# Performance work log

Hardware: AMD Instinct MI355X
Metric: run time of the kernel (lower is better)

The kernel has to match this reference:

```python
import math
import jax
import jax.numpy as jnp
from jax import lax
import numpy as np

D_MODEL = 1024
BATCH = 2
SEQ = 8192
DEPTH = 4

GRID_W = 64
CTX_LEN = 256
N_MIXERS = 3
N_ATTN_LAYERS = (DEPTH + 2) // N_MIXERS
N_RET_LAYERS = (DEPTH + 1) // N_MIXERS
N_SSM_LAYERS = DEPTH // N_MIXERS
DA_HEADS = 8
DA_HEAD_DIM = D_MODEL // (2 * DA_HEADS)
QUERY_BLOCK = 128
RET_HEADS = 4
RET_KEY_DIM = D_MODEL // RET_HEADS
RET_VAL_DIM = 2 * D_MODEL // RET_HEADS
RET_CHUNK = 128
SSM_GROUP = 16
SSM_GROUPS = D_MODEL // SSM_GROUP
SSM_STATE = 64
DT_MIN = 0.001
DT_MAX = 0.1
FFN_HIDDEN = -(-8 * D_MODEL // (3 * 256)) * 256
ROPE_THETA = 10000.0
NORM_EPS = 1e-6


def rmsnorm(x, gain):
    xf = x.astype(jnp.float32)
    y = xf * lax.rsqrt(jnp.mean(xf * xf, axis=-1, keepdims=True) + NORM_EPS)
    return (y * gain.astype(jnp.float32)).astype(x.dtype)


def modulate(h, shift, scale):
    return h * (1.0 + scale) + shift


def axial_rope_tables(rows, head_dim):
    quarter = head_dim // 4
    freqs = ROPE_THETA ** (-jnp.arange(quarter, dtype=jnp.float32) / quarter)
    row = jnp.repeat(jnp.arange(rows, dtype=jnp.float32), GRID_W)
    col = jnp.tile(jnp.arange(GRID_W, dtype=jnp.float32), rows)
    ang_r = row[:, None] * freqs
    ang_c = col[:, None] * freqs
    ang = jnp.concatenate([ang_r, ang_r, ang_c, ang_c], axis=-1)
    return jnp.cos(ang), jnp.sin(ang)


def apply_rope(x, cos, sin):
    q4 = x.shape[-1] // 4
    xr = x.reshape(x.shape[:-1] + (2, 2, q4))
    rot = jnp.stack([-xr[..., 1, :], xr[..., 0, :]], axis=-2).reshape(x.shape)
    return x * cos.astype(x.dtype) + rot * sin.astype(x.dtype)


def swiglu(h, w_gate, w_up, w_down):
    return (jax.nn.silu(h @ w_gate) * (h @ w_up)) @ w_down


def diff_softmax_attend(q, k, v, lam):
    s = jnp.einsum('bhiqd,bhikd->bhiqk', q, k, preferred_element_type=jnp.float32)
    p = jax.nn.softmax(s, axis=-1)
    a = p[:, :, 0] - lam * p[:, :, 1]
    return jnp.einsum('bhqk,bhkv->bhqv', a.astype(v.dtype), v, preferred_element_type=jnp.float32)


def diff_attention(hc, hx, w_in, w_out, lam_vec, subln, lam_init, cos, sin, ctx_out):
    bsz, seq, _ = hx.shape
    scale = DA_HEAD_DIM ** -0.5

    def project(h):
        p = h @ w_in
        n = h.shape[1]
        q = p[..., :D_MODEL].reshape(bsz, n, DA_HEADS, 2, DA_HEAD_DIM).transpose(0, 2, 3, 1, 4)
        k = p[..., D_MODEL:2 * D_MODEL].reshape(bsz, n, DA_HEADS, 2, DA_HEAD_DIM).transpose(0, 2, 3, 1, 4)
        v = p[..., 2 * D_MODEL:].reshape(bsz, n, DA_HEADS, 2 * DA_HEAD_DIM).transpose(0, 2, 1, 3)
        return q * scale, k, v

    qc, kc, vc = project(hc)
    qx, kx, vx = project(hx)
    qx = apply_rope(qx, cos, sin)
    kx = apply_rope(kx, cos, sin)
    lv = lam_vec.astype(jnp.float32)
    lam = jnp.exp(jnp.sum(lv[0] * lv[1])) - jnp.exp(jnp.sum(lv[2] * lv[3])) + lam_init

    k_all = jnp.concatenate([kc, kx], axis=3)
    v_all = jnp.concatenate([vc, vx], axis=2)
    nb = seq // QUERY_BLOCK
    qb = jnp.moveaxis(qx.reshape(bsz, DA_HEADS, 2, nb, QUERY_BLOCK, DA_HEAD_DIM), 3, 0)
    ox = lax.map(lambda q: diff_softmax_attend(q, k_all, v_all, lam), qb)
    ox = jnp.moveaxis(ox, 0, 2).reshape(bsz, DA_HEADS, seq, 2 * DA_HEAD_DIM)

    def finish(o):
        n = o.shape[2]
        o = rmsnorm(o, subln) * (1.0 - lam_init)
        return o.transpose(0, 2, 1, 3).reshape(bsz, n, D_MODEL).astype(hx.dtype) @ w_out

    yx = finish(ox)
    yc = finish(diff_softmax_attend(qc, kc, vc, lam)) if ctx_out else None
    return yc, yx


def retention_chunked(q, k, v, log_g, r0):
    bsz, nh, t, _ = q.shape
    dv = v.shape[-1]
    n = t // RET_CHUNK
    idx = jnp.arange(RET_CHUNK, dtype=jnp.float32)
    diff = idx[:, None] - idx[None, :]
    inner_decay = jnp.where(diff >= 0, jnp.exp(log_g[:, None, None] * jnp.maximum(diff, 0.0)), 0.0)
    q_decay = jnp.exp(log_g[:, None] * (idx + 1.0))[..., None]
    k_decay = jnp.exp(log_g[:, None] * (RET_CHUNK - 1.0 - idx))[..., None]
    chunk_decay = jnp.exp(log_g * RET_CHUNK)[:, None, None]

    def to_chunks(z):
        return jnp.moveaxis(z.astype(jnp.float32).reshape(bsz, nh, n, RET_CHUNK, z.shape[-1]), 2, 0)

    def step(r, qkv):
        qc, kc, vc = qkv
        s = jnp.einsum('bhqd,bhkd->bhqk', qc, kc) * inner_decay
        inner = jnp.einsum('bhqk,bhkv->bhqv', s, vc)
        cross = jnp.einsum('bhqd,bhdv->bhqv', qc * q_decay, r)
        r_new = chunk_decay * r + jnp.einsum('bhkd,bhkv->bhdv', kc * k_decay, vc)
        return r_new, inner + cross

    r_fin, out = lax.scan(step, r0, (to_chunks(q), to_chunks(k), to_chunks(v)))
    return jnp.moveaxis(out, 0, 2).reshape(bsz, nh, t, dv), r_fin


def retention(hc, hx, w_in, w_out, decay_logit, cos, sin, ctx_out):
    bsz = hx.shape[0]

    def project(h):
        p = h @ w_in
        n = h.shape[1]
        def heads(z, dh):
            return z.reshape(bsz, n, RET_HEADS, dh).transpose(0, 2, 1, 3)
        q = heads(p[..., :D_MODEL], RET_KEY_DIM)
        k = heads(p[..., D_MODEL:2 * D_MODEL], RET_KEY_DIM) * (RET_KEY_DIM ** -0.5)
        v = heads(p[..., 2 * D_MODEL:4 * D_MODEL], RET_VAL_DIM)
        g = p[..., 4 * D_MODEL:]
        return q, k, v, g

    qc, kc, vc, gc = project(hc)
    qx, kx, vx, gx = project(hx)
    qx = apply_rope(qx, cos, sin)
    kx = apply_rope(kx, cos, sin)
    log_g = jax.nn.log_sigmoid(decay_logit.astype(jnp.float32))
    zero = jnp.zeros((bsz, RET_HEADS, RET_KEY_DIM, RET_VAL_DIM), jnp.float32)

    def flip(z):
        return jnp.flip(z, axis=2)

    oc_f, rc_f = retention_chunked(qc, kc, vc, log_g[0], zero)
    oc_b, rc_b = retention_chunked(flip(qc), flip(kc), flip(vc), log_g[1], zero)
    ox_f, _ = retention_chunked(qx, kx, vx, log_g[0], rc_f)
    ox_b, _ = retention_chunked(flip(qx), flip(kx), flip(vx), log_g[1], rc_b)

    def finish(o, g):
        n = o.shape[2]
        o = o * lax.rsqrt(jnp.mean(o * o, axis=-1, keepdims=True) + NORM_EPS)
        o = o.transpose(0, 2, 1, 3).reshape(bsz, n, RET_HEADS * RET_VAL_DIM).astype(g.dtype)
        return (jax.nn.silu(g) * o) @ w_out

    yx = finish(ox_f + flip(ox_b), gx)
    yc = finish(oc_f + flip(oc_b), gc) if ctx_out else None
    return yc, yx


def ssm_combine(e1, e2):
    a1, b1 = e1
    a2, b2 = e2
    return a1 * a2, a2 * b1 + b2


def ssm_direction(u, lam_bar, b_bar, c_mat, h0, reverse):
    start, end = (-1, 0) if reverse else (0, -1)
    bu = jnp.einsum('btgh,gph->btgp', u, b_bar)
    bu = bu.at[:, start].add(lam_bar * h0)
    a = jnp.broadcast_to(lam_bar, bu.shape)
    _, h = lax.associative_scan(ssm_combine, (a, bu), axis=1, reverse=reverse)
    y = jnp.einsum('btgp,ghp->btgh', h, c_mat).real
    return y, h[:, end]


def s5_mixer(hc, hx, lam_re, lam_im, log_dt, b_re, b_im, c_re, c_im, d_skip, w_glu, ctx_out):
    f32 = jnp.float32
    lam = lax.complex(lam_re.astype(f32), lam_im.astype(f32))
    lam_bar = jnp.exp(lam * jnp.exp(log_dt.astype(f32))[..., None])
    b_bar = ((lam_bar - 1.0) / lam)[..., None] * lax.complex(b_re.astype(f32), b_im.astype(f32))
    c_mat = lax.complex(c_re.astype(f32), c_im.astype(f32))

    def to_groups(h):
        return h.astype(f32).reshape(h.shape[0], h.shape[1], SSM_GROUPS, SSM_GROUP).astype(jnp.complex64)

    u_c, u_x = to_groups(hc), to_groups(hx)
    h0 = jnp.zeros((hx.shape[0], SSM_GROUPS, SSM_STATE), jnp.complex64)
    yc_f, st_f = ssm_direction(u_c, lam_bar[0], b_bar[0], c_mat[0], h0, False)
    yc_b, st_b = ssm_direction(u_c, lam_bar[1], b_bar[1], c_mat[1], h0, True)
    yx_f, _ = ssm_direction(u_x, lam_bar[0], b_bar[0], c_mat[0], st_f, False)
    yx_b, _ = ssm_direction(u_x, lam_bar[1], b_bar[1], c_mat[1], st_b, True)

    def finish(h, y):
        y = y.reshape(h.shape) + d_skip.astype(f32) * h.astype(f32)
        g = jax.nn.gelu(y).astype(h.dtype)
        return (g @ w_glu[:, :D_MODEL]) * jax.nn.sigmoid(g @ w_glu[:, D_MODEL:])

    yx = finish(hx, yx_f + yx_b)
    yc = finish(hc, yc_f + yc_b) if ctx_out else None
    return yc, yx


def setup_inputs(seed: int = 0) -> dict:
    key = jax.random.key(seed)
    ks = jax.random.split(key, 32)
    f32 = jnp.float32
    D = D_MODEL

    def nrm(k, shape, s):
        return jax.random.normal(k, shape, f32) * s

    gamma0 = 1.0 - 2.0 ** (-5.0 - np.arange(RET_HEADS))
    logit0 = jnp.asarray(np.log(gamma0 / (1.0 - gamma0)).astype(np.float32))
    return {
        'x': nrm(ks[0], (BATCH, SEQ, D), 1.0),
        'c': nrm(ks[1], (BATCH, D), 1.0),
        'ctx': nrm(ks[2], (BATCH, CTX_LEN, D), 1.0),
        'c_ctx': nrm(ks[3], (D,), 1.0),
        'mod_w': nrm(ks[4], (DEPTH, D, 6 * D), 0.5 * D ** -0.5),
        'mod_b': nrm(ks[5], (DEPTH, 6 * D), 0.02),
        'norm_g': 1.0 + nrm(ks[6], (DEPTH, 4, D), 0.02),
        'attn_w_in': nrm(ks[7], (N_ATTN_LAYERS, D, 3 * D), D ** -0.5),
        'attn_w_out': nrm(ks[8], (N_ATTN_LAYERS, D, D), D ** -0.5),
        'attn_lambda': nrm(ks[9], (N_ATTN_LAYERS, 4, DA_HEAD_DIM), 0.1),
        'attn_subln': 1.0 + nrm(ks[10], (N_ATTN_LAYERS, 2 * DA_HEAD_DIM), 0.02),
        'ret_w_in': nrm(ks[11], (N_RET_LAYERS, D, 6 * D), D ** -0.5),
        'ret_w_out': nrm(ks[12], (N_RET_LAYERS, 2 * D, D), (2 * D) ** -0.5),
        'ret_decay_logit': logit0 + nrm(ks[13], (N_RET_LAYERS, 2, RET_HEADS), 0.1),
        'ssm_lambda_re': -0.5 + nrm(ks[14], (N_SSM_LAYERS, 2, SSM_GROUPS, SSM_STATE), 0.01),
        'ssm_lambda_im': math.pi * jnp.arange(SSM_STATE, dtype=f32) + nrm(ks[15], (N_SSM_LAYERS, 2, SSM_GROUPS, SSM_STATE), 0.01),
        'ssm_log_dt': jax.random.uniform(ks[16], (N_SSM_LAYERS, 2, SSM_GROUPS), f32, math.log(DT_MIN), math.log(DT_MAX)),
        'ssm_b_re': nrm(ks[17], (N_SSM_LAYERS, 2, SSM_GROUPS, SSM_STATE, SSM_GROUP), (2 * SSM_GROUP) ** -0.5),
        'ssm_b_im': nrm(ks[18], (N_SSM_LAYERS, 2, SSM_GROUPS, SSM_STATE, SSM_GROUP), (2 * SSM_GROUP) ** -0.5),
        'ssm_c_re': nrm(ks[19], (N_SSM_LAYERS, 2, SSM_GROUPS, SSM_GROUP, SSM_STATE), SSM_STATE ** -0.5),
        'ssm_c_im': nrm(ks[20], (N_SSM_LAYERS, 2, SSM_GROUPS, SSM_GROUP, SSM_STATE), SSM_STATE ** -0.5),
# ... rest of the reference not shown
```

## Files before the change

### kernel.hip

```cpp
#include <hip/hip_runtime.h>
#include <hip/hip_cooperative_groups.h>
#include <cstdint>
#include <cstdio>
namespace cg = cooperative_groups;

typedef unsigned short bf16;
typedef short bf16x8 __attribute__((ext_vector_type(8)));
typedef short s16x4 __attribute__((ext_vector_type(4)));
typedef float f32x2 __attribute__((ext_vector_type(2)));
typedef float f32x4 __attribute__((ext_vector_type(4)));
typedef float f32x16 __attribute__((ext_vector_type(16)));
typedef unsigned u32x2 __attribute__((ext_vector_type(2)));
typedef unsigned u32x4 __attribute__((ext_vector_type(4)));
typedef __bf16 bf16x2_t __attribute__((ext_vector_type(2)));
#define LAS __attribute__((address_space(3)))
typedef LAS unsigned char* ldsp;
typedef const LAS unsigned char* cldsp;

constexpr int D = 1024, SEQ = 8192, CTX = 256, ML = 16384, MT = 16896, FF = 2816;
constexpr float EPS = 1e-6f;
constexpr float LOG2E = 1.4426950408889634f;

constexpr size_t MiB = 1u << 20;
constexpr size_t WS_MOD = 0;
// ... 380 lines not shown
};
struct EpiRetIn {
    static constexpr bool PERM = false, AFTER_DRAIN = false;
    bf16* O; const float* rope;
    __device__ __forceinline__ void operator()(const acc_t& acc, const pg8::Unit& u, int wr, int wc, int fr, int fq) const {
        const int row0 = u.pm * 256 + wr * 64 + fr, part = u.pn >> 2;
        const bool lat = u.pm < 64;
        const float sc = (part == 1) ? 0.0625f : 1.f;
#pragma unroll
        for (int ai = 0; ai < 2; ++ai)
#pragma unroll
            for (int m = 0; m < 4; ++m) {
                const int row = row0 + ai * 128 + m * 16;
                bf16* rowp = O + (size_t)row * 4096 + u.pn * 256 + wc * 32 + 4 * fq;
                const int s = row & 8191;
#pragma unroll
                for (int bj = 0; bj < 2; ++bj) {
                    const f32x4 x0 = acc[ai][bj][m][0], x1 = acc[ai][bj][m][1];
                    f32x4 o0, o1;
                    if (part < 2) {
                        f32x4 cs0 = {1.f, 0.f, 1.f, 0.f}, cs1 = {1.f, 0.f, 1.f, 0.f};
                        if (lat) {
                            const int pos = bj ? (s & 63) : (s >> 6);
                            const f32x4* tp = (const f32x4*)(rope + (size_t)(pos * 64 + 16 * wc + 4 * fq) * 2);
                            cs0 = tp[0]; cs1 = tp[1];
                        }
                        const float c[4] = {cs0[0], cs0[2], cs1[0], cs1[2]}, sn[4] = {cs0[1], cs0[3], cs1[1], cs1[3]};
#pragma unroll
                        for (int e = 0; e < 4; ++e) { o0[e] = (x0[e] * c[e] - x1[e] * sn[e]) * sc; o1[e] = (x1[e] * c[e] + x0[e] * sn[e]) * sc; }
                    } else { o0 = x0; o1 = x1; }
                    u32x2 w0, w1; w0.x = pk2(o0[0], o0[1]); w0.y = pk2(o0[2], o0[3]); w1.x = pk2(o1[0], o1[1]); w1.y = pk2(o1[2], o1[3]);
                    *(u32x2*)(rowp + bj * 128) = w0; *(u32x2*)(rowp + bj * 128 + 16) = w1;
                }
            }
    }
};

template <class Epi> __device__ __forceinline__ void run_gemm(ldsp lds, const bf16* A, const bf16* Bt, int Mrows, int N, int K, const Epi& E) {
    pg8::Gemm g{A, Bt, Mrows, N, K}; pg8::StaticOrder S; S.init(Mrows, N, (int)gridDim.x, (int)blockIdx.x);
    pg8::gemm_phase<Epi, pg8::StaticOrder, true, true>(lds, g, S, E);
}

__device__ __forceinline__ int dest_row(int mode, int half, int c) {
    if (mode == 1) return 32 * (c >> 4) + 16 * half + (c & 15);
    if (mode == 2 && c < 2048) { const int cl = c & 255, seg = cl >> 7, hf = (cl >> 6) & 1, j = cl & 63; return (c - cl) + 32 * (seg * 4 + (j >> 4)) + 16 * hf + (j & 15); }
    return c;
}
__device__ __forceinline__ void conv_w(const float* __restrict__ W, int ldw, int K, int ncols, bf16* __restrict__ WT, int mode, int half, ldsp lds, int gw, int ngw, int lane, int wave) {
    LAS float* scr = (LAS float*)(lds + wave * 16384);
    const int nblk = ncols / 32, nitems = (K / 64) * nblk;
    for (int it = gw; it < nitems; it += ngw) {
        const int kb = it / nblk, nb = it % nblk, k0 = 64 * kb, n0 = 32 * nb;
#pragma unroll 8
        for (int i = 0; i < 32; ++i) { const int kk = 2 * i + (lane >> 5); scr[kk * 33 + (lane & 31)] = __builtin_nontemporal_load(&W[(size_t)(k0 + kk) * ldw + n0 + (lane & 31)]); }
        asm volatile("s_waitcnt lgkmcnt(0)" ::: "memory");
        const int c = lane & 7;
#pragma unroll
        for (int j = 0; j < 4; ++j) {
            const int n = (lane >> 3) + 8 * j; const LAS float* s = scr + (8 * c) * 33 + n;
            u32x4 o; o.x = pk2(s[0 * 33], s[1 * 33]); o.y = pk2(s[2 * 33], s[3 * 33]); o.z = pk2(s[4 * 33], s[5 * 33]); o.w = pk2(s[6 * 33], s[7 * 33]);
            *(u32x4*)(WT + (size_t)dest_row(mode, half, n0 + n) * K + k0 + 8 * c) = o;
        }
        asm volatile("s_waitcnt lgkmcnt(0)" ::: "memory");
    }
}

struct Params { const float* in[26]; float* out; unsigned char* ws; int ph_lo, ph_hi; };
enum { I_X = 0, I_C, I_CTX, I_CCTX, I_MODW, I_MODB, I_NORMG, I_AWIN, I_AWOUT, I_ALAM, I_ASUBLN, I_RWIN, I_RWOUT, I_RDECAY, I_SLRE, I_SLIM, I_SLOGDT,
       I_SBRE, I_SBIM, I_SCRE, I_SCIM, I_SD, I_SWGLU, I_FWG, I_FWU, I_FWD };

__device__ __forceinline__ void conv_layer(const Params& p, int l, ldsp lds, int gw, int ngw, int lane, int wave) {
    bf16* Wb = (bf16*)(p.ws + WS_W);
    const int kind = l % 3, j = l / 3;
    if (kind == 0) {
        conv_w(p.in[I_AWIN] + (size_t)j * D * 3072, 3072, D, 3072, Wb + W_IN, 0, 0, lds, gw, ngw, lane, wave);
        conv_w(p.in[I_AWOUT] + (size_t)j * D * D, D, D, D, Wb + W_OUT, 0, 0, lds, gw, ngw, lane, wave);
    } else if (kind == 1) {
        conv_w(p.in[I_RWIN], 6144, D, 4096, Wb + W_IN, 2, 0, lds, gw, ngw, lane, wave);
        conv_w(p.in[I_RWIN] + 4096, 6144, D, 2048, Wb + W_G, 0, 0, lds, gw, ngw, lane, wave);
        conv_w(p.in[I_RWOUT], D, 2048, D, Wb + W_OUT, 0, 0, lds, gw, ngw, lane, wave);
    } else {
        conv_w(p.in[I_SWGLU], 2048, D, 1024, Wb + W_OUT, 1, 0, lds, gw, ngw, lane, wave);
        conv_w(p.in[I_SWGLU] + 1024, 2048, D, 1024, Wb + W_OUT, 1, 1, lds, gw, ngw, lane, wave);
    }
    conv_w(p.in[I_FWG] + (size_t)l * D * FF, FF, D, FF, Wb + W_GU, 1, 0, lds, gw, ngw, lane, wave);
    conv_w(p.in[I_FWU] + (size_t)l * D * FF, FF, D, FF, Wb + W_GU, 1, 1, lds, gw, ngw, lane, wave);
    conv_w(p.in[I_FWD] + (size_t)l * FF * D, D, FF, D, Wb + W_DN, 0, 0, lds, gw, ngw, lane, wave);
}

__device__ __forceinline__ void mods_phase(const Params& p, ldsp lds, int tid) {
    LAS float* sil = (LAS float*)lds;
    LAS float* red = sil + 3 * 1024;
    for (int i = tid; i < 3072; i += NTHREADS) { const float v = (i < 2048) ? p.in[I_C][i] : p.in[I_CCTX][i - 2048]; sil[i] = siluf(v); }
    __syncthreads();
    float* modv = (float*)(p.ws + WS_MOD);
    const int ks = tid >> 6, c = tid & 63;
    for (int u = blockIdx.x; u < 4 * 96; u += gridDim.x) {
        const int l = u / 96, col = (u % 96) * 64 + c;
        const float* w = p.in[I_MODW] + (size_t)l * D * 6144 + col;
        float a0 = 0.f, a1 = 0.f, a2 = 0.f;
#pragma unroll 8
        for (int k = ks * 128; k < ks * 128 + 128; ++k) { const float wv = __builtin_nontemporal_load(&w[(size_t)k * 6144]); a0 += sil[k] * wv; a1 += sil[1024 + k] * wv; a2 += sil[2048 + k] * wv; }
        red[(ks * 3 + 0) * 64 + c] = a0; red[(ks * 3 + 1) * 64 + c] = a1; red[(ks * 3 + 2) * 64 + c] = a2;
        __syncthreads();
        if (tid < 192) {
            const int set = tid >> 6; float s = 0.f;
#pragma unroll
            for (int k = 0; k < 8; ++k) s += red[(k * 3 + set) * 64 + c];
            modv[((size_t)l * 3 + set) * 6144 + col] = s + p.in[I_MODB][l * 6144 + col];
        }
        __syncthreads();
    }
}
__device__ __forceinline__ void rope_tables(const Params& p, int gtid, int ngt) {
    float* ra = (float*)(p.ws + WS_ROPEA); float* rr = (float*)(p.ws + WS_ROPER);
    for (int i = gtid; i < 128 * 80; i += ngt) {
        const int pos = i / 80, jj = i % 80;
        const bool isA = jj < 16; const int j = isA ? jj : jj - 16; const float quarter = isA ? 16.f : 64.f;
        const float freq = exp2f(-(float)j / quarter * 13.287712379549449f);
        float s, c; sincos_cw((float)pos * freq, s, c);
        float* dst = isA ? ra + (pos * 16 + j) * 2 : rr + (pos * 64 + j) * 2;
        dst[0] = c; dst[1] = s;
    }
}

__device__ __forceinline__ void rows_phase(const Params& p, int mode, int nrows, const float* gA, int lm_gate, int gate_idx, bool make_u, const float* gB, int lm_u, int shift_idx, int gw, int ngw, int lane, bool final_out = false) {
    const float* modv = (const float*)(p.ws + WS_MOD);
    bf16* UY = (bf16*)(p.ws + WS_UY);
    bf16* HB = (bf16*)(p.ws + WS_HB);
    for (int row = gw; row < nrows; row += ngw) {
        const int set = row < 8192 ? 0 : (row < ML ? 1 : 2);
        bf16* hrow = HB + (size_t)row * D;
        f32x4 h[4];
        if (mode == 0) {
            const float* src = row < ML ? p.in[I_X] + (size_t)row * D : p.in[I_CTX] + (size_t)(row - ML) * D;
#pragma unroll
            for (int k = 0; k < 4; ++k) h[k] = __builtin_nontemporal_load((const f32x4*)(src + k * 256 + lane * 4));
        } else {
            f32x4 y[4]; float ss = 0.f;
#pragma unroll
            for (int k = 0; k < 4; ++k) {
                const u32x2 w = *(const u32x2*)(UY + (size_t)row * D + k * 256 + lane * 4);
                y[k] = (f32x4){bflo(w.x), bfhi(w.x), bflo(w.y), bfhi(w.y)};
                ss += y[k][0] * y[k][0] + y[k][1] * y[k][1] + y[k][2] * y[k][2] + y[k][3] * y[k][3];
            }
            const float rs = rsqrtf(wave_sum(ss) * (1.f / D) + EPS);
            const float* gate = modv + ((size_t)lm_gate * 3 + set) * 6144 + gate_idx * 1024;
#pragma unroll
            for (int k = 0; k < 4; ++k) {
                const int c0 = k * 256 + lane * 4;
                const u32x2 hw = *(const u32x2*)(hrow + c0); const f32x4 hv = {bflo(hw.x), bfhi(hw.x), bflo(hw.y), bfhi(hw.y)};
                const f32x4 gv = *(const f32x4*)(gA + c0), gt = *(const f32x4*)(gate + c0);
                h[k] = hv + gt * (y[k] * rs * gv);
            }
        }
        if (final_out) {
#pragma unroll
            for (int k = 0; k < 4; ++k) __builtin_nontemporal_store(h[k], (f32x4*)(p.out + (size_t)row * D + k * 256 + lane * 4));
        } else {
#pragma unroll
            for (int k = 0; k < 4; ++k) { u32x2 w; w.x = pk2(h[k][0], h[k][1]); w.y = pk2(h[k][2], h[k][3]); *(u32x2*)(hrow + k * 256 + lane * 4) = w; }
        }
        if (make_u) {
            float ss = 0.f;
#pragma unroll
            for (int k = 0; k < 4; ++k) ss += h[k][0] * h[k][0] + h[k][1] * h[k][1] + h[k][2] * h[k][2] + h[k][3] * h[k][3];
            const float rs = rsqrtf(wave_sum(ss) * (1.f / D) + EPS);
            const float* shift = modv + ((size_t)lm_u * 3 + set) * 6144 + shift_idx * 1024;
            const float* scale = shift + 1024;
#pragma unroll
            for (int k = 0; k < 4; ++k) {
                const int c0 = k * 256 + lane * 4;
                const f32x4 gv = *(const f32x4*)(gB + c0), sh = *(const f32x4*)(shift + c0), sc = *(const f32x4*)(scale + c0);
                const f32x4 v = (h[k] * rs * gv) * (1.f + sc) + sh;
                u32x2 w; w.x = pk2(v[0], v[1]); w.y = pk2(v[2], v[3]);
                *(u32x2*)(UY + (size_t)row * D + c0) = w;
            }
        }
    }
}

template <int K> __device__ __forceinline__ void ctx_gemm(ldsp lds, const bf16* __restrict__ A, const bf16* __restrict__ Bt, bf16* __restrict__ Y) {
    int tid = threadIdx.x; asm volatile("" : "+v"(tid));
    const int lane = tid & 63, wid = __builtin_amdgcn_readfirstlane(tid >> 6), r = lane & 31, hh = lane >> 5;
    constexpr int KQ = K / 8, NS = KQ / 16, NB = (NS % 11 == 0) ? 11 : 8;
    static_assert(NS % NB == 0, "ctx_gemm K split");
    LAS float* red = (LAS float*)lds;
    for (int tile = blockIdx.x; tile < 512; tile += gridDim.x) {
        const int tm = tile >> 5, tn = tile & 31;
        const bf16* ap = A + (size_t)(ML + tm * 32 + r) * K + wid * KQ + hh * 8;
        const bf16* bp = Bt + (size_t)(tn * 32 + r) * K + wid * KQ + hh * 8;
        f32x16 acc;
#pragma unroll
        for (int e = 0; e < 16; ++e) acc[e] = 0.f;
#pragma unroll 1
        for (int s0 = 0; s0 < NS; s0 += NB) {
            bf16x8 af[NB], bfr[NB];
#pragma unroll
            for (int s = 0; s < NB; ++s) { af[s] = *(const bf16x8*)(ap + (s0 + s) * 16); bfr[s] = *(const bf16x8*)(bp + (s0 + s) * 16); }
#pragma unroll
            for (int s = 0; s < NB; ++s) acc = mfma32(af[s], bfr[s], acc);
        }
        __syncthreads();
        LAS float* rp = red + (wid * 32) * 33 + r;
#pragma unroll
        for (int e = 0; e < 16; ++e) rp[crow(e, hh) * 33] = acc[e];
        __syncthreads();
        if (tid < 256) {
            const int row = tid >> 3, c4 = (tid & 7) * 4;
            const LAS float* sp = red + row * 33 + c4;
            float v[4];
// ... 136 lines not shown
                    *(u32x2*)(op + dv) = w;
                }
        }
        __syncthreads();
    }
#undef AT_TROW
#undef AT_LOAD
#undef AT_STORE
#undef AT_QK
#undef AT_PV
#undef AT_MAX
#undef AT_MIX
#undef AT_HEAD
#undef AT_STEP_A
#undef AT_STEP_B
#undef AT_TAIL
#undef AT_SOFT
#undef AT_PVALL
}

constexpr int RB_KST = 528;
constexpr int RB_VST = 80;
constexpr int RB_RST = 528;
constexpr int RB_K = 0, RB_V = 64 * RB_KST, RB_R = RB_V + 64 * RB_VST, RB_BUF = RB_R + 32 * RB_RST;
static_assert(2 * RB_BUF + 8 * 1024 <= LDS_BYTES - 64, "RB LDS");

__device__ __forceinline__ void retn_rb(ldsp lds, const bf16* __restrict__ P, bf16* __restrict__ OF, bf16* __restrict__ OB, const float* decay_logit) {
    int tid = threadIdx.x; asm volatile("" : "+v"(tid));
    const int lane = tid & 63, wid = __builtin_amdgcn_readfirstlane(tid >> 6), r = lane & 31, hh = lane >> 5;
    const int q4 = (lane & 15) >> 2, p4 = lane & 3, blk = (lane >> 4) & 1;
    const int n16 = lane & 15, quad = lane >> 4, tq = wid & 3, dq = wid >> 2;
    const int G_ = gridDim.x, bid_ = blockIdx.x, vb_ = (G_ % 8 == 0) ? (bid_ % 8) * (G_ / 8) + bid_ / 8 : bid_;
    for (int it = vb_; it < 256; it += G_) {
        const int b = it >> 7, h = (it >> 5) & 3, dir = (it >> 4) & 1, sl = it & 15;
        const float dl = decay_logit[dir * 4 + h];
        const float log2g = -log2f(1.f + expf(-dl));
        const float g64 = exp2f(64.f * log2g);
        bf16* Oout = (dir ? OB : OF) + h * 512 + sl * 32 + dq * 16 + n16;
        f32x16 R;
#pragma unroll
        for (int e = 0; e < 16; ++e) R[e] = 0.f;
        u32x4 k0[4], k1[4], v0, v1;
        bf16x8 qa[8], qb[8], qc[8];
        float qd[4];
#pragma unroll
        for (int j = 0; j < 4; ++j) qd[j] = exp2f((float)(tq * 16 + quad * 4 + j + 1) * log2g);
        const float kd = exp2f((float)(63 - (tid >> 2)) * log2g);
#define RB_ROWBASE(c) (((c) < 4) ? ML + b * CTX + (dir ? 3 - (c) : (c)) * 64 : b * SEQ + (dir ? 127 - ((c) - 4) : ((c) - 4)) * 64)
#define RB_IOFF(i) (dir ? 63 - (i) : (i))
        const long kstep_ = dir ? -16L * 4096 : 16L * 4096;
        const bf16* kp_ = P + (size_t)RB_IOFF(tid >> 5) * 4096 + 1024 + h * 256 + (tid & 31) * 8;
        const bf16* vp_ = P + (size_t)RB_IOFF((tid >> 2) & 63) * 4096 + 2048 + h * 512 + sl * 32 + (tid & 3) * 8;
        const bf16* qp_ = P + (size_t)RB_IOFF(tq * 16 + n16) * 4096 + h * 256 + quad * 8;
        bf16* op_ = (dir ? OB : OF) + h * 512 + sl * 32 + dq * 16 + (size_t)RB_IOFF(tq * 16 + ((lane & 31) >> 1)) * 2048 + (lane & 1) * 8;
        LAS bf16* wt_ = (LAS bf16*)(lds + 2 * RB_BUF + wid * 1024);
#define RB_LOADKV(kreg, vreg, c) do { const size_t ro_ = (size_t)RB_ROWBASE(c) * 4096; \
            _Pragma("unroll") for (int k_ = 0; k_ < 4; ++k_) kreg[k_] = *(const u32x4*)(kp_ + ro_ + k_ * kstep_); \
            if (tid < 256) vreg = *(const u32x4*)(vp_ + ro_); } while (0)
#define RB_LOADQ(QF, c) do { const bf16* q_ = qp_ + (size_t)RB_ROWBASE(c) * 4096; \
            _Pragma("unroll") for (int ks = 0; ks < 8; ++ks) QF[ks] = *(const bf16x8*)(q_ + ks * 32); } while (0)
#define RB_STOREKV(kreg, vreg, bo) do { _Pragma("unroll") for (int k_ = 0; k_ < 4; ++k_) { const int cc_ = tid + 512 * k_, i_ = cc_ >> 5, ch_ = cc_ & 31; \
                *(LAS u32x4*)(lds + (bo) + RB_K + i_ * RB_KST + ch_ * 16) = kreg[k_]; } \
            if (tid < 256) { const int i_ = tid >> 2, ch_ = tid & 3; u32x4 w_; \
                w_.x = pk2(bflo(vreg.x) * kd, bfhi(vreg.x) * kd); w_.y = pk2(bflo(vreg.y) * kd, bfhi(vreg.y) * kd); w_.z = pk2(bflo(vreg.z) * kd, bfhi(vreg.z) * kd); w_.w = pk2(bflo(vreg.w) * kd, bfhi(vreg.w) * kd); \
                *(LAS u32x4*)(lds + (bo) + RB_V + i_ * RB_VST + ch_ * 16) = w_; } } while (0)
#define RB_STORER(bo) do { _Pragma("unroll") for (int g4 = 0; g4 < 4; ++g4) { u32x2 w_; w_.x = pk2(R[4 * g4], R[4 * g4 + 1]); w_.y = pk2(R[4 * g4 + 2], R[4 * g4 + 3]); \
                *(LAS u32x2*)(lds + (bo) + RB_R + r * RB_RST + (32 * wid + 8 * g4 + 4 * hh) * 2) = w_; } } while (0)
#define RB_STEP(QF, QL, KS, VS, c, cur, nxt) do { \
            RB_STOREKV(KS, VS, nxt); \
            { const int c3_ = ((c) + 3 < 132) ? (c) + 3 : 131; RB_LOADKV(KS, VS, c3_); } \
            { const int c2_ = ((c) + 2 < 132) ? (c) + 2 : 131; RB_LOADQ(QL, c2_); } \
            { f32x4 acc_ = {0.f, 0.f, 0.f, 0.f}; \
              cldsp rt_ = lds + (cur) + RB_R + (dq * 16 + n16) * RB_RST + quad * 16; \
              _Pragma("unroll") for (int ks = 0; ks < 8; ++ks) acc_ = mfma16(QF[ks], *(const LAS bf16x8*)(rt_ + ks * 64), acc_); \
              _Pragma("unroll") for (int j = 0; j < 4; ++j) wt_[(4 * quad + j) * 24 + n16] = (bf16)(pk2(acc_[j] * qd[j], 0.f) & 0xffffu); \
              const u32x4 ov_ = *(const LAS u32x4*)(wt_ + ((lane & 31) >> 1) * 24 + (lane & 1) * 8); \
              if (lane < 32) *(u32x4*)(op_ + (size_t)RB_ROWBASE(c) * 2048) = ov_; } \
            { _Pragma("unroll") for (int e = 0; e < 16; ++e) R[e] *= g64; \
              cldsp Kb_ = lds + (cur) + RB_K + (8 * hh + q4) * RB_KST + (32 * wid + 16 * blk + 4 * p4) * 2; \
              cldsp Vb_ = lds + (cur) + RB_V + (8 * hh + q4) * RB_VST + (16 * blk + 4 * p4) * 2; \
              _Pragma("unroll") for (int ks = 0; ks < 4; ++ks) { \
                  const s16x4 alo_ = tr4(Kb_ + (16 * ks) * RB_KST), ahi_ = tr4(Kb_ + (16 * ks + 4) * RB_KST); \
                  const s16x4 blo_ = tr4(Vb_ + (16 * ks) * RB_VST), bhi_ = tr4(Vb_ + (16 * ks + 4) * RB_VST); \
                  R = mfma32(cat8(alo_, ahi_), cat8(blo_, bhi_), R); } } \
            RB_STORER(nxt); \
            __syncthreads(); __builtin_amdgcn_sched_barrier(0); } while (0)
        RB_LOADKV(k0, v0, 0); RB_STOREKV(k0, v0, 0); RB_STORER(0);
        RB_LOADKV(k1, v1, 1); RB_LOADKV(k0, v0, 2); RB_LOADQ(qa, 0); RB_LOADQ(qb, 1);
        __syncthreads();
        for (int c = 0; c < 132; c += 6) {
            RB_STEP(qa, qc, k1, v1, c, 0, RB_BUF);
            RB_STEP(qb, qa, k0, v0, c + 1, RB_BUF, 0);
            RB_STEP(qc, qb, k1, v1, c + 2, 0, RB_BUF);
            RB_STEP(qa, qc, k0, v0, c + 3, RB_BUF, 0);
            RB_STEP(qb, qa, k1, v1, c + 4, 0, RB_BUF);
            RB_STEP(qc, qb, k0, v0, c + 5, RB_BUF, 0);
        }
    }
#undef RB_ROWBASE
#undef RB_IOFF
#undef RB_LOADKV
#undef RB_LOADQ
#undef RB_STOREKV
#undef RB_STORER
#undef RB_STEP
}

constexpr int RA_QST = 528, RA_VST = 1040, RA_SST = 144;
constexpr int RA_Q = 0, RA_K = 64 * RA_QST, RA_V = 2 * 64 * RA_QST, RA_S = RA_V + 64 * RA_VST, RA_ST = RA_S + 64 * RA_SST;
static_assert(RA_ST + 64 * 4 * 4 <= LDS_BYTES, "RA LDS");

__device__ __forceinline__ void retn_ra(ldsp lds, const bf16* __restrict__ P, bf16* __restrict__ OF, const bf16* __restrict__ OB, const float* decay_logit) {
    int tid = threadIdx.x; asm volatile("" : "+v"(tid));
    const int lane = tid & 63, wid = __builtin_amdgcn_readfirstlane(tid >> 6), r = lane & 31, hh = lane >> 5;
    const int q4 = (lane & 15) >> 2, p4 = lane & 3, blk = (lane >> 4) & 1;
    for (int u = blockIdx.x; u < 2 * 4 * 132; u += gridDim.x) {
        const int b = u / 528, h = (u / 132) & 3, cc = u % 132;
        const int rowbase = cc < 4 ? ML + b * CTX + cc * 64 : b * SEQ + (cc - 4) * 64;
        const float lgf = -log2f(1.f + expf(-decay_logit[h])), lgb = -log2f(1.f + expf(-decay_logit[4 + h]));
#pragma unroll
        for (int k = 0; k < 4; ++k) {
            const int c = tid + 512 * k, i = c >> 5, ch = c & 31;
            const bf16* g = P + (size_t)(rowbase + i) * 4096 + h * 256 + ch * 8;
            *(LAS u32x4*)(lds + RA_Q + i * RA_QST + ch * 16) = *(const u32x4*)g;
            *(LAS u32x4*)(lds + RA_K + i * RA_QST + ch * 16) = *(const u32x4*)(g + 1024);
        }
#pragma unroll
        for (int k = 0; k < 8; ++k) {
            const int c = tid + 512 * k, i = c >> 6, ch = c & 63;
            *(LAS u32x4*)(lds + RA_V + i * RA_VST + ch * 16) = *(const u32x4*)(P + (size_t)(rowbase + i) * 4096 + 2048 + h * 512 + ch * 8);
        }
        __syncthreads();
        if (wid < 4) {
            const int kj = wid >> 1, qi = wid & 1;
            f32x16 s;
#pragma unroll
            for (int e = 0; e < 16; ++e) s[e] = 0.f;
#pragma unroll
            for (int ks = 0; ks < 16; ++ks) {
                const bf16x8 a = *(const LAS bf16x8*)(lds + RA_K + (kj * 32 + r) * RA_QST + (ks * 16 + hh * 8) * 2);
                const bf16x8 bb = *(const LAS bf16x8*)(lds + RA_Q + (qi * 32 + r) * RA_QST + (ks * 16 + hh * 8) * 2);
// ... 192 lines not shown
        *(unsigned*)(Hs + (size_t)(b * 264 + cl) * 128) = pk2(hr, hi);
        const float nr = ar * hr - ai * hi + xv[k][0], ni = ar * hi + ai * hr + xv[k][1]; hr = nr; hi = ni;
    }
}
__device__ __forceinline__ void s5_y(const Params& p, ldsp lds, int tid) {
    asm volatile("" : "+v"(tid));
    const int lane = tid & 63, wid = __builtin_amdgcn_readfirstlane(tid >> 6), n = lane & 15, quad = lane >> 4;
    const bf16* U = (const bf16*)(p.ws + WS_UY); const bf16* Mt = (const bf16*)(p.ws + WS_P + P_S5_M); const bf16* Zt = (const bf16*)(p.ws + WS_P + P_S5_Z);
    const bf16* Hs = (const bf16*)(p.ws + WS_P + P_S5_H); bf16* Og = (bf16*)(p.ws + WS_P + P_S5_O);
    const float* dsk = p.in[I_SD];
    for (int i = tid; i < 2 * 1024; i += NTHREADS) *(LAS u32x4*)(lds + (i >> 10) * 32768 + (i & 1023) * 16) = (u32x4){0u, 0u, 0u, 0u};
    const int G_ = gridDim.x, bid_ = blockIdx.x, vb_ = (G_ % 8 == 0) ? (bid_ % 8) * (G_ / 8) + bid_ / 8 : bid_;
    for (int u = vb_; u < 64 * 33; u += G_) {
        const int ct = u >> 6, g = u & 63, cidx = ct * 16 + n, row0 = s5_row0(cidx);
        __syncthreads();
        for (int i = tid; i < 2 * 1024; i += NTHREADS) { const int dir = i >> 10, c = i & 1023;
            *(LAS u32x4*)(lds + dir * 32768 + 16384 + c * 16) = *(const u32x4*)(Mt + (size_t)(g * 2 + dir) * 8448 + 256 + (size_t)c * 8); }
        bf16x8 uf[16], hf[2][4];
#pragma unroll
        for (int ks = 0; ks < 16; ++ks) uf[ks] = *(const bf16x8*)(U + (size_t)(row0 + 2 * ks + (quad >> 1)) * D + g * 16 + 8 * (quad & 1));
#pragma unroll
        for (int dir = 0; dir < 2; ++dir)
#pragma unroll
            for (int kk = 0; kk < 4; ++kk) hf[dir][kk] = *(const bf16x8*)(Hs + ((size_t)(g * 2 + dir) * 528 + cidx) * 128 + kk * 32 + 8 * quad);
        __syncthreads();
        for (int tt = 0; tt < 4; ++tt) {
            const int t = wid * 4 + tt;
            f32x4 acc = {0.f, 0.f, 0.f, 0.f};
            cldsp mf = lds + (t + 32 - (quad >> 1)) * 512 + n * 32 + (quad & 1) * 16;
            cldsp mb = lds + 32768 + (32 - t + (quad >> 1)) * 512 + n * 32 + (quad & 1) * 16;
#pragma unroll
            for (int ks = 0; ks < 16; ++ks) {
                if (2 * ks <= t) acc = mfma16(*(const LAS bf16x8*)(mf - ks * 1024), uf[ks], acc);
                if (2 * ks + 1 >= t) acc = mfma16(*(const LAS bf16x8*)(mb + ks * 1024), uf[ks], acc);
            }
#pragma unroll
            for (int dir = 0; dir < 2; ++dir)
#pragma unroll
                for (int kk = 0; kk < 4; ++kk)
                    acc = mfma16(*(const bf16x8*)(Zt + (size_t)(g * 2 + dir) * 65536 + (size_t)(t * 16 + n) * 128 + kk * 32 + 8 * quad), hf[dir][kk], acc);
            const size_t off = (size_t)(row0 + t) * D + g * 16 + 4 * quad;
            const u32x2 uw = *(const u32x2*)(U + off);
            const f32x4 dv = *(const f32x4*)(dsk + g * 16 + 4 * quad);
            const float y0 = acc[0] + dv[0] * bflo(uw.x), y1 = acc[1] + dv[1] * bfhi(uw.x), y2 = acc[2] + dv[2] * bflo(uw.y), y3 = acc[3] + dv[3] * bfhi(uw.y);
            u32x2 w; w.x = pk2(gelu_tanh(y0), gelu_tanh(y1)); w.y = pk2(gelu_tanh(y2), gelu_tanh(y3));
            *(u32x2*)(Og + off) = w;
        }
    }
}


#define PHASE_BEGIN if (ph >= p.ph_lo && ph < p.ph_hi) {
#define PHASE_END   if (ph + 1 < p.ph_hi) { if (ph == 0) grid.sync(); else xcd_barrier(bar); } } ++ph;
#define PHASE_END_F(nosync) if (!(nosync) && ph + 1 < p.ph_hi) { xcd_barrier(bar); } } ++ph;
template <int L> __device__ __forceinline__ void layer_body(const Params& p, cg::grid_group& grid, const XcdBarrier& bar, ldsp lds, int& ph) {
    const int tid = threadIdx.x, lane = tid & 63, wave = __builtin_amdgcn_readfirstlane(tid >> 6);
    const int G = gridDim.x;
    const int gw = blockIdx.x * 8 + wave, ngw = G * 8;
    const int gtid = blockIdx.x * NTHREADS + tid;
    bf16* Wb = (bf16*)(p.ws + WS_W);
    bf16* UY = (bf16*)(p.ws + WS_UY);
    unsigned char* Pr = p.ws + WS_P;
    const float* normg = p.in[I_NORMG];
    (void)gtid; (void)lane;

        constexpr int l = L; constexpr int kind = L % 3, j = L / 3;
        constexpr bool last = (L == 3);
        constexpr int Mrows = last ? ML : MT;
        if constexpr (kind == 0) {
            PHASE_BEGIN
                EpiAttnIn E{(bf16*)Pr, (const float*)(p.ws + WS_ROPEA)};
                run_gemm(lds, UY, Wb + W_IN, MT, 3072, D, E);
            PHASE_END
            PHASE_BEGIN
                attn_phase(lds, (const bf16*)Pr, (bf16*)(Pr + P_ATT_O), p.in[I_ALAM] + j * 256, p.in[I_ASUBLN] + j * 128, 0.8f - 0.6f * expf(-0.3f * (float)l), !last);
            PHASE_END
            PHASE_BEGIN
                EpiStore E{UY, D};
                run_gemm(lds, (const bf16*)(Pr + P_ATT_O), Wb + W_OUT, ML, D, D, E);
                if (!last) ctx_gemm<1024>(lds, (const bf16*)(Pr + P_ATT_O), Wb + W_OUT, UY);
            PHASE_END
        } else if constexpr (kind == 1) {
            PHASE_BEGIN
                EpiRetIn E{(bf16*)Pr, (const float*)(p.ws + WS_ROPER)};
                run_gemm(lds, UY, Wb + W_IN, MT, 4096, D, E);
            PHASE_END
            PHASE_BEGIN
                retn_rb(lds, (const bf16*)Pr, (bf16*)(Pr + P_RET_OF), (bf16*)(Pr + P_RET_OB), p.in[I_RDECAY]);
            PHASE_END
            PHASE_BEGIN
                retn_ra(lds, (const bf16*)Pr, (bf16*)(Pr + P_RET_OF), (const bf16*)(Pr + P_RET_OB), p.in[I_RDECAY]);
            PHASE_END
            PHASE_BEGIN
                EpiRetGate E{(bf16*)(Pr + P_RET_OF), 2048};
                run_gemm(lds, UY, Wb + W_G, MT, 2048, D, E);
            PHASE_END
            PHASE_BEGIN
                EpiStore E{UY, D};
                run_gemm(lds, (const bf16*)(Pr + P_RET_OF), Wb + W_OUT, ML, D, 2048, E);
                if (!last) ctx_gemm<2048>(lds, (const bf16*)(Pr + P_RET_OF), Wb + W_OUT, UY);
            PHASE_END
        } else {
            PHASE_BEGIN
                s5_x(p, tid);
            PHASE_END
            PHASE_BEGIN
                s5_scan(p, gtid);
                conv_layer(p, 2, lds, gw, ngw, lane, wave);
            PHASE_END
            PHASE_BEGIN
                s5_y(p, lds, tid);
            PHASE_END
            PHASE_BEGIN
                EpiPair<1> E{UY, D};
                run_gemm(lds, (const bf16*)(Pr + P_S5_O), Wb + W_OUT, Mrows, 2048, D, E);
            PHASE_END
        }
        PHASE_BEGIN
            rows_phase(p, 1, Mrows, normg + l * 4096 + 1 * 1024, l, 2, true, normg + l * 4096 + 2 * 1024, l, 3, gw, ngw, lane);
        PHASE_END
        PHASE_BEGIN
            EpiPair<0> E{(bf16*)Pr, FF};
            run_gemm(lds, UY, Wb + W_GU, Mrows, 2 * FF, D, E);
        PHASE_END
        PHASE_BEGIN
            EpiStore E{UY, D};
            run_gemm(lds, (const bf16*)Pr, Wb + W_DN, ML, D, FF, E);
            if (!last) ctx_gemm<FF>(lds, (const bf16*)Pr, Wb + W_DN, UY);
        PHASE_END
        PHASE_BEGIN
            rows_phase(p, 1, Mrows, normg + l * 4096 + 3 * 1024, l, 5, !last, normg + (last ? 0 : (l + 1) * 4096), last ? 0 : l + 1, 0, gw, ngw, lane, last);
            if (!last) {
                __syncthreads();
                if (l != 1) conv_layer(p, l + 1, lds, gw, ngw, lane, wave);
                if (l == 1) { __syncthreads(); s5_tables(p, lds, tid); }
            }
        PHASE_END_F(last)
    }
__global__ void __launch_bounds__(NTHREADS, 2) fwd_megakernel(Params p) {
    extern __shared__ __attribute__((aligned(16))) unsigned char lds_raw[];
    cg::grid_group grid = cg::this_grid();
    ldsp lds = (ldsp)lds_raw;
    const int tid = threadIdx.x, lane = tid & 63, wave = __builtin_amdgcn_readfirstlane(tid >> 6);
    const int G = gridDim.x;
    const int gw = blockIdx.x * 8 + wave, ngw = G * 8;
    const int gtid = blockIdx.x * NTHREADS + tid, ngt = G * NTHREADS;
    bf16* Wb = (bf16*)(p.ws + WS_W);
    bf16* UY = (bf16*)(p.ws + WS_UY);
    unsigned char* Pr = p.ws + WS_P;
    const float* normg = p.in[I_NORMG];
    int ph = 0;
    if (tid < 16) ((LAS unsigned*)(lds + LDS_BYTES - 64))[tid] = 0u;
    __syncthreads();
    const XcdBarrier bar = xcd_barrier_post((unsigned*)(p.ws + WS_BAR), (volatile LAS unsigned*)(lds + LDS_BYTES - 64));

    PHASE_BEGIN
        mods_phase(p, lds, tid);
        rope_tables(p, gtid, ngt);
        __syncthreads();
        conv_layer(p, 0, lds, gw, ngw, lane, wave);
    PHASE_END
    PHASE_BEGIN
        rows_phase(p, 0, MT, nullptr, 0, 0, true, normg + 0 * 4096 + 0 * 1024, 0, 0, gw, ngw, lane);
    PHASE_END
    layer_body<0>(p, grid, bar, lds, ph);
    layer_body<1>(p, grid, bar, lds, ph);
    layer_body<2>(p, grid, bar, lds, ph);
    layer_body<3>(p, grid, bar, lds, ph);
#undef PHASE_BEGIN
#undef PHASE_END
#undef PHASE_END_F
}

extern "C" void kernel_launch(void* const* d_in, const int* in_sizes, int n_in, void* d_out, int out_size, void* d_ws, size_t ws_size, hipStream_t stream) {
    static int grid_blocks = 0;
    if (grid_blocks == 0) {
        if (n_in != 26 || out_size != ML * D || ws_size < WS_END) { fprintf(stderr, "kernel_launch: unexpected shapes (n_in %d out %d ws %zu need %zu)\n", n_in, out_size, ws_size, (size_t)WS_END); grid_blocks = -1; return; }
        int dev = 0, cus = 0, per_cu = 0;
        hipGetDevice(&dev);
        hipDeviceGetAttribute(&cus, hipDeviceAttributeMultiprocessorCount, dev);
        hipFuncSetAttribute((const void*)fwd_megakernel, hipFuncAttributeMaxDynamicSharedMemorySize, LDS_BYTES);
        hipOccupancyMaxActiveBlocksPerMultiprocessor(&per_cu, (const void*)fwd_megakernel, NTHREADS, LDS_BYTES);
        if (per_cu < 1) { fprintf(stderr, "kernel_launch: occupancy query returned %d\n", per_cu); per_cu = 1; }
        (void)hipGetLastError();
        grid_blocks = cus;
    }
    if (grid_blocks < 0) return;
    Params p{};
    for (int i = 0; i < 26; ++i) p.in[i] = (const float*)d_in[i];
    p.out = (float*)d_out; p.ws = (unsigned char*)d_ws; p.ph_lo = 0; p.ph_hi = 1000;
    if (hipMemsetAsync((char*)d_ws + WS_BAR, 0, 16384, stream) != hipSuccess) { fprintf(stderr, "kernel_launch: memset failed\n"); return; }
    void* args[] = {&p};
    hipError_t e = hipLaunchCooperativeKernel((const void*)fwd_megakernel, dim3(grid_blocks), dim3(NTHREADS), args, LDS_BYTES, stream);
    if (e != hipSuccess) fprintf(stderr, "cooperative launch failed: %s (grid %d)\n", hipGetErrorString(e), grid_blocks);
}
```

Measured before the change: 5.073 ms.

## Drop nontemporal loads/stores, restructure retention output MFMA per wave, simplify final barrier

Replaces nontemporal loads and stores with ordinary cached accesses in weight conversion, the modulation GEMV, input rows and the final output. In the retention kernel, only waves 0-3 now compute query-times-state output tiles, each doing two 16-row MFMA tiles through a wider LDS transpose buffer, instead of all eight waves doing one tile each. The special final-phase barrier macro is removed, so the last phase now also issues a barrier. These are mixed changes that trade cache behaviour and per-wave work balance against one extra barrier at the end.

```diff
diff --git a/kernel.hip b/kernel.hip
--- a/kernel.hip
+++ b/kernel.hip
@@ -456,7 +456,7 @@
     for (int it = gw; it < nitems; it += ngw) {
         const int kb = it / nblk, nb = it % nblk, k0 = 64 * kb, n0 = 32 * nb;
 #pragma unroll 8
-        for (int i = 0; i < 32; ++i) { const int kk = 2 * i + (lane >> 5); scr[kk * 33 + (lane & 31)] = __builtin_nontemporal_load(&W[(size_t)(k0 + kk) * ldw + n0 + (lane & 31)]); }
+        for (int i = 0; i < 32; ++i) { const int kk = 2 * i + (lane >> 5); scr[kk * 33 + (lane & 31)] = W[(size_t)(k0 + kk) * ldw + n0 + (lane & 31)]; }
         asm volatile("s_waitcnt lgkmcnt(0)" ::: "memory");
         const int c = lane & 7;
 #pragma unroll
@@ -504,7 +504,7 @@
         const float* w = p.in[I_MODW] + (size_t)l * D * 6144 + col;
         float a0 = 0.f, a1 = 0.f, a2 = 0.f;
 #pragma unroll 8
-        for (int k = ks * 128; k < ks * 128 + 128; ++k) { const float wv = __builtin_nontemporal_load(&w[(size_t)k * 6144]); a0 += sil[k] * wv; a1 += sil[1024 + k] * wv; a2 += sil[2048 + k] * wv; }
+        for (int k = ks * 128; k < ks * 128 + 128; ++k) { const float wv = w[(size_t)k * 6144]; a0 += sil[k] * wv; a1 += sil[1024 + k] * wv; a2 += sil[2048 + k] * wv; }
         red[(ks * 3 + 0) * 64 + c] = a0; red[(ks * 3 + 1) * 64 + c] = a1; red[(ks * 3 + 2) * 64 + c] = a2;
         __syncthreads();
         if (tid < 192) {
@@ -539,7 +539,7 @@
         if (mode == 0) {
             const float* src = row < ML ? p.in[I_X] + (size_t)row * D : p.in[I_CTX] + (size_t)(row - ML) * D;
 #pragma unroll
-            for (int k = 0; k < 4; ++k) h[k] = __builtin_nontemporal_load((const f32x4*)(src + k * 256 + lane * 4));
+            for (int k = 0; k < 4; ++k) h[k] = *(const f32x4*)(src + k * 256 + lane * 4);
         } else {
             f32x4 y[4]; float ss = 0.f;
 #pragma unroll
@@ -560,7 +560,7 @@
         }
         if (final_out) {
 #pragma unroll
-            for (int k = 0; k < 4; ++k) __builtin_nontemporal_store(h[k], (f32x4*)(p.out + (size_t)row * D + k * 256 + lane * 4));
+            for (int k = 0; k < 4; ++k) *(f32x4*)(p.out + (size_t)row * D + k * 256 + lane * 4) = h[k];
         } else {
 #pragma unroll
             for (int k = 0; k < 4; ++k) { u32x2 w; w.x = pk2(h[k][0], h[k][1]); w.y = pk2(h[k][2], h[k][3]); *(u32x2*)(hrow + k * 256 + lane * 4) = w; }
@@ -803,8 +803,8 @@
         const bf16* kp_ = P + (size_t)RB_IOFF(tid >> 5) * 4096 + 1024 + h * 256 + (tid & 31) * 8;
         const bf16* vp_ = P + (size_t)RB_IOFF((tid >> 2) & 63) * 4096 + 2048 + h * 512 + sl * 32 + (tid & 3) * 8;
         const bf16* qp_ = P + (size_t)RB_IOFF(tq * 16 + n16) * 4096 + h * 256 + quad * 8;
-        bf16* op_ = (dir ? OB : OF) + h * 512 + sl * 32 + dq * 16 + (size_t)RB_IOFF(tq * 16 + ((lane & 31) >> 1)) * 2048 + (lane & 1) * 8;
-        LAS bf16* wt_ = (LAS bf16*)(lds + 2 * RB_BUF + wid * 1024);
+        bf16* op_ = (dir ? OB : OF) + h * 512 + sl * 32 + (size_t)RB_IOFF(tq * 16 + (lane >> 2)) * 2048 + (lane & 3) * 8;
+        LAS bf16* wt_ = (LAS bf16*)(lds + 2 * RB_BUF + (wid & 3) * 2048);
 #define RB_LOADKV(kreg, vreg, c) do { const size_t ro_ = (size_t)RB_ROWBASE(c) * 4096; \
             _Pragma("unroll") for (int k_ = 0; k_ < 4; ++k_) kreg[k_] = *(const u32x4*)(kp_ + ro_ + k_ * kstep_); \
             if (tid < 256) vreg = *(const u32x4*)(vp_ + ro_); } while (0)
@@ -820,13 +820,16 @@
 #define RB_STEP(QF, QL, KS, VS, c, cur, nxt) do { \
             RB_STOREKV(KS, VS, nxt); \
             { const int c3_ = ((c) + 3 < 132) ? (c) + 3 : 131; RB_LOADKV(KS, VS, c3_); } \
-            { const int c2_ = ((c) + 2 < 132) ? (c) + 2 : 131; RB_LOADQ(QL, c2_); } \
-            { f32x4 acc_ = {0.f, 0.f, 0.f, 0.f}; \
-              cldsp rt_ = lds + (cur) + RB_R + (dq * 16 + n16) * RB_RST + quad * 16; \
-              _Pragma("unroll") for (int ks = 0; ks < 8; ++ks) acc_ = mfma16(QF[ks], *(const LAS bf16x8*)(rt_ + ks * 64), acc_); \
-              _Pragma("unroll") for (int j = 0; j < 4; ++j) wt_[(4 * quad + j) * 24 + n16] = (bf16)(pk2(acc_[j] * qd[j], 0.f) & 0xffffu); \
-              const u32x4 ov_ = *(const LAS u32x4*)(wt_ + ((lane & 31) >> 1) * 24 + (lane & 1) * 8); \
-              if (lane < 32) *(u32x4*)(op_ + (size_t)RB_ROWBASE(c) * 2048) = ov_; } \
+            if (wid < 4) { const int c2_ = ((c) + 2 < 132) ? (c) + 2 : 131; RB_LOADQ(QL, c2_); } \
+            if (wid < 4) { f32x4 acc0_ = {0.f, 0.f, 0.f, 0.f}, acc1_ = {0.f, 0.f, 0.f, 0.f}; \
+              cldsp rt_ = lds + (cur) + RB_R + n16 * RB_RST + quad * 16; \
+              _Pragma("unroll") for (int ks = 0; ks < 8; ++ks) { \
+                  acc0_ = mfma16(QF[ks], *(const LAS bf16x8*)(rt_ + ks * 64), acc0_); \
+                  acc1_ = mfma16(QF[ks], *(const LAS bf16x8*)(rt_ + 16 * RB_RST + ks * 64), acc1_); } \
+              _Pragma("unroll") for (int j = 0; j < 4; ++j) { wt_[(4 * quad + j) * 40 + n16] = (bf16)(pk2(acc0_[j] * qd[j], 0.f) & 0xffffu); \
+                  wt_[(4 * quad + j) * 40 + 16 + n16] = (bf16)(pk2(acc1_[j] * qd[j], 0.f) & 0xffffu); } \
+              const u32x4 ov_ = *(const LAS u32x4*)(wt_ + (lane >> 2) * 40 + (lane & 3) * 8); \
+              *(u32x4*)(op_ + (size_t)RB_ROWBASE(c) * 2048) = ov_; } \
             { _Pragma("unroll") for (int e = 0; e < 16; ++e) R[e] *= g64; \
               cldsp Kb_ = lds + (cur) + RB_K + (8 * hh + q4) * RB_KST + (32 * wid + 16 * blk + 4 * p4) * 2; \
               cldsp Vb_ = lds + (cur) + RB_V + (8 * hh + q4) * RB_VST + (16 * blk + 4 * p4) * 2; \
@@ -837,7 +840,7 @@
             RB_STORER(nxt); \
             __syncthreads(); __builtin_amdgcn_sched_barrier(0); } while (0)
         RB_LOADKV(k0, v0, 0); RB_STOREKV(k0, v0, 0); RB_STORER(0);
-        RB_LOADKV(k1, v1, 1); RB_LOADKV(k0, v0, 2); RB_LOADQ(qa, 0); RB_LOADQ(qb, 1);
+        RB_LOADKV(k1, v1, 1); RB_LOADKV(k0, v0, 2); if (wid < 4) { RB_LOADQ(qa, 0); RB_LOADQ(qb, 1); }
         __syncthreads();
         for (int c = 0; c < 132; c += 6) {
             RB_STEP(qa, qc, k1, v1, c, 0, RB_BUF);
@@ -1136,7 +1139,6 @@
 
 #define PHASE_BEGIN if (ph >= p.ph_lo && ph < p.ph_hi) {
 #define PHASE_END   if (ph + 1 < p.ph_hi) { if (ph == 0) grid.sync(); else xcd_barrier(bar); } } ++ph;
-#define PHASE_END_F(nosync) if (!(nosync) && ph + 1 < p.ph_hi) { xcd_barrier(bar); } } ++ph;
 template <int L> __device__ __forceinline__ void layer_body(const Params& p, cg::grid_group& grid, const XcdBarrier& bar, ldsp lds, int& ph) {
     const int tid = threadIdx.x, lane = tid & 63, wave = __builtin_amdgcn_readfirstlane(tid >> 6);
     const int G = gridDim.x;
@@ -1219,7 +1221,7 @@
                 if (l != 1) conv_layer(p, l + 1, lds, gw, ngw, lane, wave);
                 if (l == 1) { __syncthreads(); s5_tables(p, lds, tid); }
             }
-        PHASE_END_F(last)
+        PHASE_END
     }
 __global__ void __launch_bounds__(NTHREADS, 2) fwd_megakernel(Params p) {
     extern __shared__ __attribute__((aligned(16))) unsigned char lds_raw[];
@@ -1253,7 +1255,6 @@
     layer_body<3>(p, grid, bar, lds, ph);
 #undef PHASE_BEGIN
 #undef PHASE_END
-#undef PHASE_END_F
 }
 
 extern "C" void kernel_launch(void* const* d_in, const int* in_sizes, int n_in, void* d_out, int out_size, void* d_ws, size_t ws_size, hipStream_t stream) {
```

Result: no change. 5.052 ms, median of 2 (-0.4%).
